# Optimization experiments

Hardware: AMD Instinct MI355X
Metric: run time of the kernel (lower is better)

The kernel has to match this reference:

```python
import math
import jax, jax.numpy as jnp
from jax import lax

D_MODEL = 1024
BATCH = 8
SEQ = 4096
DEPTH = 2

CTX_LEN = 256
GRID_W = 64
Q_BLOCK = 128
ROPE_BASE = 10000.0
EPS = 1e-6

GQA_HEADS = 8
GQA_KV_HEADS = 2
GQA_HEAD_DIM = 64
MLA_HEADS = 8
MLA_Q_RANK = 256
MLA_KV_RANK = 128
MLA_NOPE_DIM = 64
MLA_ROPE_DIM = 32
MLA_V_DIM = 64
ATTN_WIDTH = GQA_HEADS * GQA_HEAD_DIM + MLA_HEADS * MLA_V_DIM
ATTN_SPLITS = (GQA_HEADS * GQA_HEAD_DIM, GQA_KV_HEADS * GQA_HEAD_DIM, GQA_KV_HEADS * GQA_HEAD_DIM,
               MLA_Q_RANK, MLA_KV_RANK, MLA_ROPE_DIM, ATTN_WIDTH)
ATTN_IN = (GQA_HEADS + 2 * GQA_KV_HEADS) * GQA_HEAD_DIM + MLA_Q_RANK + MLA_KV_RANK + MLA_ROPE_DIM + ATTN_WIDTH
HY_WIDTH = D_MODEL
HY_ORDER = 2
HY_SHORT = 3
HY_BANDS = 16
HY_EMB = 1 + 2 * HY_BANDS
HY_FFN = 64
HY_FAST_DECAY = 0.3
HY_SLOW_DECAY = 1.5
HY_DECAY_TARGET = 1e-2


def _f32(a):
    return a.astype(jnp.float32)


def split_cols(p, sizes):
    out, start = [], 0
    for n in sizes:
        out.append(p[..., start:start + n])
        start += n
    return out


def rms_norm(x, w):
    xf = _f32(x)
    y = xf * lax.rsqrt(jnp.mean(xf * xf, axis=-1, keepdims=True) + EPS)
    return (y * _f32(w)).astype(x.dtype)


def modulate(x, norm_w, shift, scale):
    return rms_norm(x, norm_w) * (1 + scale) + shift


def axial_rope_tables(n_tokens, rot_dim):
    n_rows = n_tokens // GRID_W
    rows = jnp.repeat(jnp.arange(n_rows, dtype=jnp.int32), GRID_W)
    cols = jnp.tile(jnp.arange(GRID_W, dtype=jnp.int32), n_rows)
    quarter = rot_dim // 4
    inv_freq = ROPE_BASE ** (-jnp.arange(quarter, dtype=jnp.float32) / quarter)
    ang_r = _f32(rows)[:, None] * inv_freq
    ang_c = _f32(cols)[:, None] * inv_freq
    return (jnp.cos(ang_r), jnp.sin(ang_r), jnp.cos(ang_c), jnp.sin(ang_c))


def rotate_pairs(x, cos, sin):
    a, b = jnp.split(x, 2, axis=-1)
    return jnp.concatenate([a * cos - b * sin, b * cos + a * sin], axis=-1)


def apply_axial_rope(x, tables):
    cr, sr, cc, sc = (t[:, None, :].astype(x.dtype) for t in tables)
    xr, xc = jnp.split(x, 2, axis=-1)
    return jnp.concatenate([rotate_pairs(xr, cr, sr), rotate_pairs(xc, cc, sc)], axis=-1)


def block_attention(q, k, v, scale):
    B, Lq, Hkv, G, d = q.shape
    nb = Lq // Q_BLOCK
    kf, vf = _f32(k), _f32(v)
    qb = jnp.moveaxis(q.reshape(B, nb, Q_BLOCK, Hkv, G, d), 1, 0)

    def one_block(qi):
        s = jnp.einsum("bqhgd,bkhd->bhgqk", _f32(qi), kf) * scale
        p = jax.nn.softmax(s, axis=-1)
        return jnp.einsum("bhgqk,bkhe->bqhge", p, vf)

    o = lax.map(one_block, qb)
    return jnp.moveaxis(o, 0, 1).reshape(B, Lq, Hkv * G, v.shape[-1]).astype(v.dtype)


def attn_project(h, w_in, q_norm_w, k_norm_w, cq_norm_w, ckv_norm_w, w_uq, w_ukv, rope_a, rope_m):
    B, L, _ = h.shape
    q_a, k_a, v_a, c_q, c_kv, k_pe, gate = split_cols(h @ w_in, ATTN_SPLITS)
    q_a = rms_norm(q_a.reshape(B, L, GQA_HEADS, GQA_HEAD_DIM), q_norm_w)
    k_a = rms_norm(k_a.reshape(B, L, GQA_KV_HEADS, GQA_HEAD_DIM), k_norm_w)
    v_a = v_a.reshape(B, L, GQA_KV_HEADS, GQA_HEAD_DIM)
    q_m = (rms_norm(c_q, cq_norm_w) @ w_uq).reshape(B, L, MLA_HEADS, MLA_NOPE_DIM + MLA_ROPE_DIM)
    kv_m = (rms_norm(c_kv, ckv_norm_w) @ w_ukv).reshape(B, L, MLA_HEADS, MLA_NOPE_DIM + MLA_V_DIM)
    q_nope, q_pe = q_m[..., :MLA_NOPE_DIM], q_m[..., MLA_NOPE_DIM:]
    k_nope, v_m = kv_m[..., :MLA_NOPE_DIM], kv_m[..., MLA_NOPE_DIM:]
    k_pe = k_pe.reshape(B, L, 1, MLA_ROPE_DIM)
    if rope_a is not None:
        q_a = apply_axial_rope(q_a, rope_a)
        k_a = apply_axial_rope(k_a, rope_a)
        q_pe = apply_axial_rope(q_pe, rope_m)
        k_pe = apply_axial_rope(k_pe, rope_m)
    q_m = jnp.concatenate([q_nope, q_pe], axis=-1)
    k_m = jnp.concatenate([k_nope, jnp.broadcast_to(k_pe, (B, L, MLA_HEADS, MLA_ROPE_DIM))], axis=-1)
    return q_a, k_a, v_a, q_m, k_m, v_m, gate


def attn_mixer(h_lat, h_ctx, w_in, q_norm_w, k_norm_w, cq_norm_w, ckv_norm_w, w_uq, w_ukv, w_out, with_ctx_out):
    L = h_lat.shape[1]
    rope_a = axial_rope_tables(L, GQA_HEAD_DIM)
    rope_m = axial_rope_tables(L, MLA_ROPE_DIM)
    lq_a, lk_a, lv_a, lq_m, lk_m, lv_m, l_gate = attn_project(
        h_lat, w_in, q_norm_w, k_norm_w, cq_norm_w, ckv_norm_w, w_uq, w_ukv, rope_a, rope_m)
    cq_a, ck_a, cv_a, cq_m, ck_m, cv_m, c_gate = attn_project(
        h_ctx, w_in, q_norm_w, k_norm_w, cq_norm_w, ckv_norm_w, w_uq, w_ukv, None, None)

    def mix(q_a, q_m, gate, k_a, v_a, k_m, v_m):
        B, Lq = q_a.shape[:2]
        o_a = block_attention(q_a.reshape(B, Lq, GQA_KV_HEADS, GQA_HEADS // GQA_KV_HEADS, GQA_HEAD_DIM),
                              k_a, v_a, GQA_HEAD_DIM ** -0.5)
        o_m = block_attention(q_m[:, :, :, None, :], k_m, v_m, (MLA_NOPE_DIM + MLA_ROPE_DIM) ** -0.5)
        o = jnp.concatenate([o_a.reshape(B, Lq, -1), o_m.reshape(B, Lq, -1)], axis=-1)
        return (o * jax.nn.silu(gate)) @ w_out

    y_lat = mix(lq_a, lq_m, l_gate,
                jnp.concatenate([ck_a, lk_a], axis=1), jnp.concatenate([cv_a, lv_a], axis=1),
                jnp.concatenate([ck_m, lk_m], axis=1), jnp.concatenate([cv_m, lv_m], axis=1))
    y_ctx = mix(cq_a, cq_m, c_gate, ck_a, cv_a, ck_m, cv_m) if with_ctx_out else None
    return y_lat, y_ctx


def hyena_filters(L, w1, b1, w2, b2, w3, b3, freq):
    t = jnp.linspace(0.0, 1.0, L, dtype=jnp.float32)[:, None]
    w = (2.0 * math.pi / L) * jnp.arange(L, dtype=jnp.float32)[:, None]
    bands = jnp.linspace(1e-4, HY_BANDS - 1, HY_BANDS, dtype=jnp.float32)
    emb = jnp.concatenate([t, jnp.cos(w * bands), -jnp.sin(w * bands)], axis=-1)
    hid = jnp.sin(_f32(freq) * (emb @ _f32(w1) + _f32(b1)))
    hid = jnp.sin(_f32(freq) * (hid @ _f32(w2) + _f32(b2)))
    h = (hid @ _f32(w3) + _f32(b3)).reshape(L, HY_ORDER, 2, HY_WIDTH)
    max_decay = math.log(HY_DECAY_TARGET) / HY_FAST_DECAY
    min_decay = math.log(HY_DECAY_TARGET) / HY_SLOW_DECAY
    deltas = jnp.linspace(min_decay, max_decay, HY_WIDTH, dtype=jnp.float32)
    h = h * jnp.exp(-t * jnp.abs(deltas))[:, None, None, :]
    fwd, bwd = h[:, :, 0], h[:, :, 1]
    kern = jnp.concatenate([fwd, jnp.zeros((1, HY_ORDER, HY_WIDTH), jnp.float32), bwd[:0:-1]], axis=0)
    kern = kern / jnp.sum(jnp.abs(kern), axis=0, keepdims=True)
    return jnp.fft.rfft(kern, axis=0)


def long_conv(u, k_f, skip):
    L = u.shape[1]
    uf = _f32(u)
    y = jnp.fft.irfft(jnp.fft.rfft(uf, n=2 * L, axis=1) * k_f, n=2 * L, axis=1)[:, :L]
    return (y + uf * _f32(skip)).astype(u.dtype)


def short_conv(u, w, b):
    L = u.shape[1]
    pad = HY_SHORT // 2
    up = jnp.pad(u, ((0, 0), (pad, pad), (0, 0)))
    return sum(up[:, j:j + L] * w[j] for j in range(HY_SHORT)) + b


def hyena_mixer(h, w_in, conv_w, conv_b, f_w1, f_b1, f_w2, f_b2, f_w3, f_b3, freq, skip, w_out):
    L = h.shape[1]
    p = h @ w_in
    u = short_conv(p[..., :(HY_ORDER + 1) * HY_WIDTH], conv_w, conv_b)
    gate = p[..., (HY_ORDER + 1) * HY_WIDTH:]
    parts = jnp.split(u, HY_ORDER + 1, axis=-1)
    k_f = hyena_filters(L, f_w1, f_b1, f_w2, f_b2, f_w3, f_b3, freq)
    z = parts[0]
    for o in range(HY_ORDER):
        z = parts[o + 1] * long_conv(z, k_f[:, o], skip[o])
    return (z * jax.nn.silu(gate)) @ w_out


def setup_inputs(seed: int = 0) -> dict:
    key = jax.random.key(seed)
    ks = jax.random.split(key, 32)
    n_attn = (DEPTH + 1) // 2
    n_hy = DEPTH // 2
    f32 = jnp.float32

    def nrm(k, shape, fan_in):
        return jax.random.normal(k, shape, f32) * fan_in ** -0.5

    def gain(k, shape):
        return 1.0 + 0.05 * jax.random.normal(k, shape, f32)

    def small(k, shape, s=0.02):
        return s * jax.random.normal(k, shape, f32)

    return {
        "x": jax.random.normal(ks[0], (BATCH, SEQ, D_MODEL), f32),
        "c": jax.random.normal(ks[1], (BATCH, D_MODEL), f32),
        "ctx": jax.random.normal(ks[2], (BATCH, CTX_LEN, D_MODEL), f32),
        "c_ctx": jax.random.normal(ks[3], (D_MODEL,), f32),
        "ada_w": nrm(ks[4], (DEPTH, D_MODEL, 3 * D_MODEL), D_MODEL),
        "ada_b": small(ks[5], (DEPTH, 3 * D_MODEL)),
        "norm_w": gain(ks[6], (DEPTH, D_MODEL)),
        "attn_w_in": nrm(ks[7], (n_attn, D_MODEL, ATTN_IN), D_MODEL),
        "attn_q_norm": gain(ks[8], (n_attn, GQA_HEAD_DIM)),
        "attn_k_norm": gain(ks[9], (n_attn, GQA_HEAD_DIM)),
        "mla_q_norm": gain(ks[10], (n_attn, MLA_Q_RANK)),
        "mla_kv_norm": gain(ks[11], (n_attn, MLA_KV_RANK)),
        "mla_w_uq": nrm(ks[12], (n_attn, MLA_Q_RANK, MLA_HEADS * (MLA_NOPE_DIM + MLA_ROPE_DIM)), MLA_Q_RANK),
        "mla_w_ukv": nrm(ks[13], (n_attn, MLA_KV_RANK, MLA_HEADS * (MLA_NOPE_DIM + MLA_V_DIM)), MLA_KV_RANK),
        "attn_w_out": nrm(ks[14], (n_attn, ATTN_WIDTH, D_MODEL), ATTN_WIDTH),
        "hy_w_in": nrm(ks[15], (n_hy, D_MODEL, (HY_ORDER + 2) * HY_WIDTH), D_MODEL),
        "hy_conv_w": nrm(ks[16], (n_hy, HY_SHORT, (HY_ORDER + 1) * HY_WIDTH), HY_SHORT),
        "hy_conv_b": small(ks[17], (n_hy, (HY_ORDER + 1) * HY_WIDTH)),
        "hy_ffn_w1": nrm(ks[18], (n_hy, HY_EMB, HY_FFN), HY_EMB),
        "hy_ffn_b1": small(ks[19], (n_hy, HY_FFN), 0.1),
        "hy_ffn_w2": nrm(ks[20], (n_hy, HY_FFN, HY_FFN), HY_FFN),
        "hy_ffn_b2": small(ks[21], (n_hy, HY_FFN), 0.1),
        "hy_ffn_w3": nrm(ks[22], (n_hy, HY_FFN, HY_ORDER * 2 * HY_WIDTH), HY_FFN),
        "hy_ffn_b3": small(ks[23], (n_hy, HY_ORDER * 2 * HY_WIDTH), 0.1),
        "hy_freq": gain(ks[24], (n_hy, HY_FFN)),
        "hy_skip": small(ks[25], (n_hy, HY_ORDER, HY_WIDTH), 0.1),
        "hy_w_out": nrm(ks[26], (n_hy, HY_WIDTH, D_MODEL), HY_WIDTH),
        "final_norm_w": gain(ks[27], (D_MODEL,)),
    }


def reference(x, c, ctx, c_ctx, ada_w, ada_b, norm_w, attn_w_in, attn_q_norm, attn_k_norm,
              mla_q_norm, mla_kv_norm, mla_w_uq, mla_w_ukv, attn_w_out, hy_w_in, hy_conv_w, hy_conv_b,
              hy_ffn_w1, hy_ffn_b1, hy_ffn_w2, hy_ffn_b2, hy_ffn_w3, hy_ffn_b3, hy_freq, hy_skip,
              hy_w_out, final_norm_w):
    last_attn = (DEPTH - 1) - ((DEPTH - 1) % 2)
    s_lat = jax.nn.silu(c)
# ... rest of the reference not shown
```

## Files before the change

### kernel.hip

```cpp
#include <hip/hip_runtime.h>
#include <hip/hip_cooperative_groups.h>
#include <cstdio>
#include <cstdint>
namespace cg = cooperative_groups;

#ifndef MK_LAUNCHES
#define MK_LAUNCHES 1
#endif

#ifndef PROBE_REPEAT
#define PROBE_REPEAT -1
#endif
#ifndef DBG_SKIP
#define DBG_SKIP 0
#endif
#define DEV __device__ __forceinline__
typedef unsigned short bf16_t;
typedef short bf16x8 __attribute__((ext_vector_type(8)));
typedef short s16x4 __attribute__((ext_vector_type(4)));
typedef float f32x16 __attribute__((ext_vector_type(16)));
typedef float f32x4 __attribute__((ext_vector_type(4)));
typedef float f32x2 __attribute__((ext_vector_type(2)));
typedef unsigned u32x4 __attribute__((ext_vector_type(4)));
typedef unsigned u32x2 __attribute__((ext_vector_type(2)));
// ... 208 lines not shown
    DEV void operator()(int i0, int j0, const f32x16& a, int l31, int hi) const {
        const int t = j0 + l31; const float tn = (float)t * (1.0f / 4095.0f);
        const float dmin = -3.0701134573253945f, dmax = -15.350567286626973f;
#pragma unroll
        for (int r = 0; r < 16; ++r) {
            const int n = i0 + crow(r, hi); const int c = n & 1023, od = n >> 10, o = od >> 1, dir = od & 1;
            const float delta = fabsf(dmin + (float)c * ((dmax - dmin) / 1023.0f));
            const float v = (a[r] + b3[n]) * __expf(-tn * delta);
            bf16_t* g = GR + ((size_t)(o * 1024 + c)) * 8192;
            if (dir == 0) g[4096 - t] = f2bf(v);
            else { if (t == 0) g[0] = 0; else g[4096 + t] = f2bf(v); }
        }
    }
};
DEV void filt_sums(const Params& p) {
    const int wid = TID() >> 6, lane = TID() & 63; bf16_t* GR = (bf16_t*)(p.ws + WS_GR); float* ssum = (float*)(p.ws + WS_SSUM);
    for (int row = blockIdx.x * 8 + wid; row < 2048; row += gridDim.x * 8) {
        bf16_t* g = GR + (size_t)row * 8192; float s = 0.f;
        u32x4 w[16];
#pragma unroll
        for (int j = 0; j < 16; ++j) w[j] = *(const u32x4*)(g + (j * 64 + lane) * 8);
#pragma unroll
        for (int j = 0; j < 16; ++j) { float v[8]; unpack8(w[j], v);
            if (j == 0 && lane == 0) v[0] = 0.f;
#pragma unroll
            for (int e = 0; e < 8; ++e) s += fabsf(v[e]); }
        s = wave_sum(s);
        if (lane == 0) ssum[row] = s;
    }
}

namespace pg8 {
#define PG8_LAS __attribute__((address_space(3)))
typedef short bf16x8 __attribute__((ext_vector_type(8)));
typedef float f32x4 __attribute__((ext_vector_type(4)));
typedef unsigned u32x4 __attribute__((ext_vector_type(4)));
constexpr int BM = 256, BK = 64, HALF = 128, HTB = HALF * BK * 2  , STAGE_BYTES = 8 * HTB, NXCD = 8, WGM = 8;

__host__ __device__ __forceinline__ int lds_byte(int r, int c) { const int st = (r >> 4) * 2 + (c >> 5), rr = r & 15, cc = c & 31, ob = rr * 64 + cc * 2; return st * 1024 + (ob ^ (((ob >> 9) & 1) << 5)); }
__host__ __device__ __forceinline__ void stage_rc(int b, int& R, int& C) { const int st = b / 1024, sb = b % 1024, swz = sb ^ (((sb >> 9) & 1) << 5); R = (st >> 1) * 16 + swz / 64; C = (st & 1) * 32 + (swz % 64) / 2; }
__host__ __device__ __forceinline__ int perm32(int rho) { const int n = rho >> 4, i = rho & 15; return 8 * (i >> 2) + 4 * n + (i & 3); }

struct Unit { int pm, pn; };
struct Gemm { const bf16_t* A; const bf16_t* Bt; int M, N, K; };

struct StaticOrder {
    int nM, nN, nwg, G, c;
    __host__ __device__ void init(int M, int N, int G_, int c_) { nM = M / BM; nN = N / BM; nwg = nM * nN; G = G_; c = c_; }
    __host__ __device__ bool next(int i, Unit& u) const {
        const long L = (long)i * G + c; if (L >= nwg) return false;
        int wgid = (int)L; { const int q = nwg / NXCD, r = nwg % NXCD, xcd = wgid % NXCD, off = wgid / NXCD; wgid = (xcd < r ? xcd * (q + 1) : r * (q + 1) + (xcd - r) * q) + off; }
        const int nig = WGM * nN, gid = wgid / nig, fm = gid * WGM, gsz = (nM - fm) < WGM ? (nM - fm) : WGM;
        u.pm = fm + ((wgid % nig) % gsz); u.pn = (wgid % nig) / gsz; return true;
    }
    __device__ __forceinline__ void a_ready(const Unit&) const {}
    __device__ __forceinline__ void done(const Unit&) const {}
};

__device__ __forceinline__ unsigned cvt_pk_bf16(float lo, float hi) { unsigned r; asm volatile("v_cvt_pk_bf16_f32 %0, %1, %2" : "=v"(r) : "v"(lo), "v"(hi)); return r; }
typedef float f32x2 __attribute__((ext_vector_type(2)));

struct EpiBf16 {
    static constexpr bool PERM = true, AFTER_DRAIN = false;
    bf16_t* O; size_t ldc; int split_cols; size_t split_stride;
    __device__ __forceinline__ void operator()(const f32x4 (&acc)[2][2][4][2], const Unit& u, int wr, int wc, int fr, int fq) const {
        const int row0 = u.pm * BM + wr * 64 + fr; int colt = u.pn * BM; bf16_t* base = O;
        if (split_cols) { const int t = colt / split_cols; base += (size_t)t * split_stride; colt -= t * split_cols; }
        const int col0 = colt + wc * 32 + 8 * fq;
#pragma unroll
        for (int ai = 0; ai < 2; ++ai)
#pragma unroll
            for (int m = 0; m < 4; ++m) { bf16_t* rowp = base + (size_t)(row0 + ai * HALF + m * 16) * ldc + col0;
#pragma unroll
                for (int bj = 0; bj < 2; ++bj) { const f32x4 v0 = acc[ai][bj][m][0], v1 = acc[ai][bj][m][1];
                    u32x4 w; w.x = cvt_pk_bf16(v0[0], v0[1]); w.y = cvt_pk_bf16(v0[2], v0[3]); w.z = cvt_pk_bf16(v1[0], v1[1]); w.w = cvt_pk_bf16(v1[2], v1[3]);
                    *(u32x4*)(rowp + bj * HALF) = w; } }
    }
};

struct EpiUkvPg {
    static constexpr bool PERM = true, AFTER_DRAIN = false;
    bf16_t* KM; bf16_t* VM;
    __device__ __forceinline__ void operator()(const f32x4 (&acc)[2][2][4][2], const Unit& u, int wr, int wc, int fr, int fq) const {
        asm volatile("" : "+v"(fr), "+v"(fq));
        const int row0 = u.pm * BM + wr * 64 + fr; const int e0 = 32 * wc + 8 * fq;
        const bool isk = (wc < 2);
        bf16_t* base = isk ? KM + (size_t)row0 * 768 + 2 * u.pn * 96 + e0 : VM + (size_t)row0 * 512 + 2 * u.pn * 64 + (e0 - 64);
        const int ld = isk ? 768 : 512, hs = isk ? 96 : 64;
#pragma unroll
        for (int ai = 0; ai < 2; ++ai)
#pragma unroll
            for (int m = 0; m < 4; ++m)
#pragma unroll
                for (int bj = 0; bj < 2; ++bj) { const f32x4 v0 = acc[ai][bj][m][0], v1 = acc[ai][bj][m][1];
                    u32x4 w; w.x = cvt_pk_bf16(v0[0], v0[1]); w.y = cvt_pk_bf16(v0[2], v0[3]); w.z = cvt_pk_bf16(v1[0], v1[1]); w.w = cvt_pk_bf16(v1[2], v1[3]);
                    *(u32x4*)(base + (ai * HALF + m * 16) * ld + bj * hs) = w; }
    }
};
struct EpiUqPg {
    static constexpr bool PERM = true, AFTER_DRAIN = false;
    bf16_t* QM; const float* cos32; const float* sin32; float sc;
    __device__ __forceinline__ void operator()(const f32x4 (&acc)[2][2][4][2], const Unit& u, int wr, int wc, int fr, int fq) const {
        asm volatile("" : "+v"(fr), "+v"(fq));
        const int row0 = u.pm * BM + wr * 64 + fr;
        bf16_t* base = QM + (size_t)row0 * 768 + u.pn * BM + 32 * wc + 8 * fq;
        const int g0 = 8 * u.pn + wc;
        const bool sgn = (fq & 1) != 0;
#pragma unroll
        for (int bj = 0; bj < 2; ++bj) { const bool pe = (((g0 + 4 * bj) % 3) == 2);
#pragma unroll
            for (int ai = 0; ai < 2; ++ai)
#pragma unroll
                for (int m = 0; m < 4; ++m) { const int rr = ai * HALF + m * 16; u32x4 w;
#pragma unroll
                    for (int n = 0; n < 2; ++n) { f32x4 v = acc[ai][bj][m][n];
                        if (pe) { f32x4 o;
#pragma unroll
                            for (int e = 0; e < 4; ++e) o[e] = __shfl_xor(v[e], 16);
                            const int l = (row0 + rr) & 4095, pos = (fq < 2) ? (l >> 6) : (l & 63);
                            const f32x4 cv = *(const f32x4*)(cos32 + pos * 8 + 4 * n), sv = *(const f32x4*)(sin32 + pos * 8 + 4 * n);
                            v = sgn ? (v * cv + o * sv) : (v * cv - o * sv); }
                        v = v * sc;
                        if (n == 0) { w.x = cvt_pk_bf16(v[0], v[1]); w.y = cvt_pk_bf16(v[2], v[3]); } else { w.z = cvt_pk_bf16(v[0], v[1]); w.w = cvt_pk_bf16(v[2], v[3]); } }
                    *(u32x4*)(base + rr * 768 + bj * HALF) = w;
                    asm volatile("" ::: "memory"); } }
    }
};
struct EpiResF32 {
    static constexpr bool PERM = false, AFTER_DRAIN = false;
    const float* base; float* out; const float* mod; float gmul;
    __device__ __forceinline__ void operator()(const f32x4 (&acc)[2][2][4][2], const Unit& u, int wr, int wc, int fr, int fq) const {
        const int row0 = u.pm * BM + wr * 64 + fr, col0 = u.pn * BM + wc * 32 + 4 * fq, b = (u.pm * BM) >> 12;
        f32x4 g[2][2];
#pragma unroll
        for (int bj = 0; bj < 2; ++bj)
#pragma unroll
            for (int n = 0; n < 2; ++n) g[bj][n] = *(const f32x4*)(mod + b * 3072 + 2048 + col0 + bj * HALF + n * 16) * gmul;
#pragma unroll
        for (int ai = 0; ai < 2; ++ai) {
            f32x4 pre[4][2][2];
#pragma unroll
            for (int m = 0; m < 4; ++m) { const size_t off = (size_t)(row0 + ai * HALF + m * 16) * 1024 + col0;
#pragma unroll
                for (int bj = 0; bj < 2; ++bj)
#pragma unroll
                    for (int n = 0; n < 2; ++n) pre[m][bj][n] = *(const f32x4*)(base + off + bj * HALF + n * 16); }
#pragma unroll
            for (int m = 0; m < 4; ++m) { const size_t off = (size_t)(row0 + ai * HALF + m * 16) * 1024 + col0;
#pragma unroll
                for (int bj = 0; bj < 2; ++bj)
#pragma unroll
                    for (int n = 0; n < 2; ++n) *(f32x4*)(out + off + bj * HALF + n * 16) = pre[m][bj][n] + g[bj][n] * acc[ai][bj][m][n]; }
        }
    }
};
template <class Epi, class Sched, bool ALIGN_EPI = false, bool SP2 = false>
__device__ __forceinline__ void gemm_phase(PG8_LAS unsigned char* lds, const Gemm g, const Sched& S, const Epi& E) {
    int tid_ = TID(); asm volatile("" : "+v"(tid_));
    const int tid = tid_, wid = __builtin_amdgcn_readfirstlane(tid >> 6), lane = tid & 63, wr = wid >> 2, wc = wid & 3, fr = lane & 15, fq = lane >> 4;
    const int K = g.K, nt = K / BK;
    unsigned voffA[2], voffB[2];
#pragma unroll
    for (int i = 0; i < 2; ++i) { int R, C; stage_rc(tid * 16 + i * 8192, R, C); const int Rb = Epi::PERM ? ((R & ~31) + perm32(R & 31)) : R;
        voffA[i] = (unsigned)(R * K + C) * 2u; voffB[i] = (unsigned)(Rb * K + C) * 2u; }
    const size_t kstep = (size_t)(BK * 2);
    const size_t hstep = (size_t)HALF * K * 2;
    const size_t tstep = 2 * hstep;
    const unsigned ldsw = (unsigned)wid * 1024u;
    const int aoff = lds_byte(wr * 64 + fr, fq * 8), boff = lds_byte(wc * 32 + fr, fq * 8);
#define PG8_SA(b, h) (((b) * 2 + (h)) * HTB)
#define PG8_SB(b, h) ((4 + (b) * 2 + (h)) * HTB)
#define PG8_STAGE(bufoff, gbase, voff) do { _Pragma("unroll") for (int _i = 0; _i < 2; ++_i) \
        __builtin_amdgcn_global_load_lds((const unsigned*)((const char*)(gbase) + (voff)[_i]), (PG8_LAS unsigned*)(lds + (bufoff) + ldsw + _i * 8192), 16, 0, 0); } while (0)
#define PG8_LDA(dst, b, h) do { _Pragma("unroll") for (int m = 0; m < 4; ++m) _Pragma("unroll") for (int k = 0; k < 2; ++k) dst[m][k] = *(const PG8_LAS bf16x8*)(lds + PG8_SA(b, h) + aoff + m * 2048 + k * 1024); } while (0)
#define PG8_LDB(dst, b, h) do { _Pragma("unroll") for (int n = 0; n < 2; ++n) _Pragma("unroll") for (int k = 0; k < 2; ++k) dst[n][k] = *(const PG8_LAS bf16x8*)(lds + PG8_SB(b, h) + boff + n * 2048 + k * 1024); } while (0)
#define PG8_MMA(ai, bj, At, Bt) do { __builtin_amdgcn_s_setprio(1); _Pragma("unroll") for (int m = 0; m < 4; ++m) _Pragma("unroll") for (int n = 0; n < 2; ++n) _Pragma("unroll") for (int k = 0; k < 2; ++k) \
        acc[ai][bj][m][n] = __builtin_amdgcn_mfma_f32_16x16x32_bf16(Bt[n][k], At[m][k], acc[ai][bj][m][n], 0, 0, 0); __builtin_amdgcn_s_setprio(0); } while (0)
#define PG8_WAIT_V(n) asm volatile("s_waitcnt vmcnt(" #n ")" ::: "memory")
#define PG8_WAIT_L(n) asm volatile("s_waitcnt lgkmcnt(" #n ")" ::: "memory")
#define PG8_BAR __builtin_amdgcn_s_barrier()
#define PG8_SCHED __builtin_amdgcn_sched_barrier(0)
    Unit cur, nxt; int ui = 0;
    if (!S.next(0, cur)) return;
    f32x4 acc[2][2][4][2];
#pragma unroll
    for (int a = 0; a < 2; ++a)
// ... 709 lines not shown
        const int ch1 = ch + 1 < 1024 ? ch + 1 : ch; const u32x4 t = *(const u32x4*)(gr + ch1 * 8); f.b[rnd] = (ch + 1 < 1024) ? t : (u32x4){0u, 0u, 0u, 0u}; }
}
DEV void filt_store(char* lds, const FiltRegs& f, int tid) {
#pragma unroll
    for (int rnd = 0; rnd < 2; ++rnd) { const int ch = tid + rnd * 512; const u32x4 a = f.a[rnd], bq = f.b[rnd];
        const unsigned w[8] = {a.x, a.y, a.z, a.w, bq.x, bq.y, bq.z, bq.w};
        char* fp = lds + CV_UB + ch * 16;
        *(u32x4*)(fp) = a;
        u32x4 c1, c2, c3;
        c1.x = __builtin_amdgcn_alignbit(w[1], w[0], 16); c1.y = __builtin_amdgcn_alignbit(w[2], w[1], 16); c1.z = __builtin_amdgcn_alignbit(w[3], w[2], 16); c1.w = __builtin_amdgcn_alignbit(w[4], w[3], 16);
        c2 = (u32x4){w[1], w[2], w[3], w[4]};
        c3.x = __builtin_amdgcn_alignbit(w[2], w[1], 16); c3.y = __builtin_amdgcn_alignbit(w[3], w[2], 16); c3.z = __builtin_amdgcn_alignbit(w[4], w[3], 16); c3.w = __builtin_amdgcn_alignbit(w[5], w[4], 16);
        *(u32x4*)(fp + CV_FS) = c1; *(u32x4*)(fp + 2 * CV_FS) = c2; *(u32x4*)(fp + 3 * CV_FS) = c3; }
}
#define CV_T(k) (64 * (4 * (2 * wid + ((k) >> 3)) + (l31 >> 3)) + 32 * (((k) >> 2) & 1) + 8 * ((k) & 3) + 4 * hi)
#define CV_LANE_IDS() int tid = TID(); asm volatile("" : "+v"(tid));   \
    const int lane = tid & 63, wid = __builtin_amdgcn_readfirstlane(tid >> 6), l31 = lane & 31, hi = lane >> 5, eb = l31 & 7; (void)eb; (void)hi; (void)wid
DEV void conv_stage_load(char* lds, const Params& p, int c) {
    CV_LANE_IDS();
    const bf16_t* PT = (const bf16_t*)(p.ws + WS_PT); const bf16_t* GR = (const bf16_t*)(p.ws + WS_GR);
    FiltRegs f0; filt_load(f0, GR + (size_t)c * 8192, tid);
    Raw3 ru[16];
#pragma unroll
    for (int k = 0; k < 16; ++k) { const int i = tid + k * 512, b = i >> 10, t = (i & 1023) * 4; ru[k] = ld_raw3(PT + ((size_t)(b * 4096 + c)) * 4096, t); }
    for (int i = tid; i < 8 * 98; i += 512) { const int b = i / 98, j = i % 98;
        const int e = (j < 48) ? j * 4 : (CV_PADL + SEQ + (j - 48) * 4); *(u32x2*)(lds + b * CV_RS + e * 2) = (u32x2){0u, 0u}; }
    const float w0 = p.conv_w[c], w1 = p.conv_w[3072 + c], w2 = p.conv_w[6144 + c], bias = p.conv_b[c];
#pragma unroll
    for (int k = 0; k < 16; ++k) { const int i = tid + k * 512, b = i >> 10, t = (i & 1023) * 4; float u[4]; sconv_raw(ru[k], w0, w1, w2, bias, u);
        u32x2 w; w.x = pk2(u[0], u[1]); w.y = pk2(u[2], u[3]); *(u32x2*)(lds + b * CV_RS + (CV_PADL + t) * 2) = w; }
    filt_store(lds, f0, tid);
}
DEV void conv_stage_epi0(char* lds, const Params& p, int c, const f32x16 (&acc)[2][2]) {
    CV_LANE_IDS();
    const bf16_t* PT = (const bf16_t*)(p.ws + WS_PT); const bf16_t* GR = (const bf16_t*)(p.ws + WS_GR); const float* ssum = (const float*)(p.ws + WS_SSUM);
    FiltRegs f1; filt_load(f1, GR + (size_t)(1024 + c) * 8192, tid);
    const bf16_t* px1 = PT + ((size_t)(eb * 4096 + 1024 + c)) * 4096;
    Raw3 r1[16];
#pragma unroll
    for (int k = 0; k < 16; ++k) r1[k] = ld_raw3(px1, CV_T(k));
    const float a0 = p.conv_w[1024 + c], a1 = p.conv_w[3072 + 1024 + c], a2 = p.conv_w[6144 + 1024 + c], ab = p.conv_b[1024 + c];
    const float invs = 1.0f / ssum[c], sk = p.skip[c];
#pragma unroll
    for (int k = 0; k < 16; ++k) { const int n = k >> 3, mt = (k >> 2) & 1, g = k & 3; const int t = CV_T(k);
        float x1[4]; sconv_raw(r1[k], a0, a1, a2, ab, x1);
        char* up = lds + eb * CV_RS + (CV_PADL + t) * 2; const u32x2 vw = *(const u32x2*)up;
        const float z0 = x1[0] * (acc[n][mt][4 * g] * invs + sk * lo_bf(vw.x)), z1 = x1[1] * (acc[n][mt][4 * g + 1] * invs + sk * hi_bf(vw.x));
        const float z2 = x1[2] * (acc[n][mt][4 * g + 2] * invs + sk * lo_bf(vw.y)), z3 = x1[3] * (acc[n][mt][4 * g + 3] * invs + sk * hi_bf(vw.y));
        u32x2 w; w.x = pk2(z0, z1); w.y = pk2(z2, z3); *(u32x2*)up = w; }
    filt_store(lds, f1, tid);
}
DEV void conv_stage_epi1(char* lds, const Params& p, int c, const f32x16 (&acc)[2][2]) {
    CV_LANE_IDS();
    const bf16_t* PT = (const bf16_t*)(p.ws + WS_PT); const float* ssum = (const float*)(p.ws + WS_SSUM); bf16_t* OG2 = (bf16_t*)(p.ws + WS_OG2);
    const bf16_t* px2 = PT + ((size_t)(eb * 4096 + 2048 + c)) * 4096; const bf16_t* pg = PT + ((size_t)(eb * 4096 + 3072 + c)) * 4096;
    Raw3 r2[16]; u32x2 rg[16];
#pragma unroll
    for (int k = 0; k < 16; ++k) { r2[k] = ld_raw3(px2, CV_T(k)); rg[k] = *(const u32x2*)(pg + CV_T(k)); }
    const float b0 = p.conv_w[2048 + c], b1 = p.conv_w[3072 + 2048 + c], b2 = p.conv_w[6144 + 2048 + c], bb = p.conv_b[2048 + c];
    const float invs = 1.0f / ssum[1024 + c], sk = p.skip[1024 + c];
#pragma unroll
    for (int k = 0; k < 16; ++k) { const int n = k >> 3, mt = (k >> 2) & 1, g = k & 3; const int t = CV_T(k);
        float x2[4]; sconv_raw(r2[k], b0, b1, b2, bb, x2);
        const u32x2 zw = *(const u32x2*)(lds + eb * CV_RS + (CV_PADL + t) * 2);
        const float y0 = x2[0] * silu(lo_bf(rg[k].x)) * (acc[n][mt][4 * g] * invs + sk * lo_bf(zw.x)), y1 = x2[1] * silu(hi_bf(rg[k].x)) * (acc[n][mt][4 * g + 1] * invs + sk * hi_bf(zw.x));
        const float y2 = x2[2] * silu(lo_bf(rg[k].y)) * (acc[n][mt][4 * g + 2] * invs + sk * lo_bf(zw.y)), y3 = x2[3] * silu(hi_bf(rg[k].y)) * (acc[n][mt][4 * g + 3] * invs + sk * hi_bf(zw.y));
        u32x2 w; w.x = pk2(y0, y1); w.y = pk2(y2, y3); *(u32x2*)(OG2 + ((size_t)(eb * 1024 + c)) * 4096 + t) = w; }
}
DEV void conv_stage_mfma(const char* lds, f32x16 (&acc)[2][2]) { CV_LANE_IDS(); conv_mfma_loop(lds, acc, wid, lane); }
DEV void conv_unit2(char* lds, const Params& p, int c) {
    conv_stage_load(lds, p, c);
    __syncthreads();
    f32x16 acc[2][2];
    conv_stage_mfma(lds, acc);
    __syncthreads();
    conv_stage_epi0(lds, p, c, acc);
    __syncthreads();
    conv_stage_mfma(lds, acc);
    conv_stage_epi1(lds, p, c, acc);
    __syncthreads();
}
#undef CV_T
#undef CV_LANE_IDS

#define XB_TMO      128
#define XB_XCNT(j)  (256  + 64 * (j))
#define XB_XSUB(j)  (1280 + 64 * (j))
#define XB_XGEN(j)  (2304 + 64 * (j))
#define XB_TOP      3328
#define XB_TOPGEN   3392
#define XCD_BAR_WORDS 3456
#define XB_SPIN_CAP (1u << 20)
DEV unsigned xb_ld(unsigned* p) { return __hip_atomic_load(p, __ATOMIC_RELAXED, __HIP_MEMORY_SCOPE_AGENT); }
DEV unsigned xb_add(unsigned* p, unsigned v) { return __hip_atomic_fetch_add(p, v, __ATOMIC_RELAXED, __HIP_MEMORY_SCOPE_AGENT); }
DEV unsigned xb_xcc_id() { return (unsigned)__builtin_amdgcn_s_getreg((3 << 11) | 20) & 0xFu; }
#define XB_SPIN(cond, bar) do { unsigned _sp = 0; while (cond) { __builtin_amdgcn_s_sleep(1); \
    if ((++_sp & 255u) == 0u) { if (xb_ld(&(bar)[XB_TMO])) break; if (_sp > XB_SPIN_CAP) { atomicAdd(&(bar)[XB_TMO], 1u); break; } } } } while (0)
struct XcdBarrier { unsigned* bar; unsigned x; volatile LAS unsigned* st; };
DEV XcdBarrier xcd_barrier_post(unsigned* bar, volatile LAS unsigned* st) {
    XcdBarrier b; b.bar = bar; b.x = xb_xcc_id(); b.st = st;
    if (TID() == 0) (void)xb_add(&bar[XB_XCNT(b.x)], 1u);
    return b;
}
DEV void xcd_barrier_complete(unsigned* bar, unsigned x, unsigned& nloc, unsigned& nx) {
    const unsigned G = gridDim.x * gridDim.y * gridDim.z;
    unsigned sum, cnt, mine, sp = 0u;
    for (;;) {
        sum = 0u; cnt = 0u; mine = 0u;
#pragma unroll
        for (unsigned j = 0; j < 16; ++j) { const unsigned c = xb_ld(&bar[XB_XCNT(j)]); sum += c; cnt += (c > 0u) ? 1u : 0u; mine = (j == x) ? c : mine; }
        if (sum == G) break;
        __builtin_amdgcn_s_sleep(1);
        if ((++sp & 255u) == 0u) { if (xb_ld(&bar[XB_TMO])) break; if (sp > XB_SPIN_CAP) { atomicAdd(&bar[XB_TMO], 1u); break; } }
    }
    nloc = mine > 0u ? mine : 1u; nx = cnt > 0u ? cnt : 1u;
}
DEV void xcd_barrier(const XcdBarrier& b) {
    asm volatile("s_waitcnt vmcnt(0)" ::: "memory");
    __syncthreads();
    if (TID() == 0) {
        unsigned* bar = b.bar;
        __builtin_amdgcn_s_waitcnt(0);
        unsigned nloc = b.st[0], nx = b.st[1];
        if (nloc == 0u) { xcd_barrier_complete(bar, b.x, nloc, nx); b.st[0] = nloc; b.st[1] = nx; }
        const unsigned old = xb_add(&bar[XB_XSUB(b.x)], 1u);
        const unsigned gen = old / nloc;
        if (old + 1u == (gen + 1u) * nloc) {
            __builtin_amdgcn_fence(__ATOMIC_RELEASE, "agent");
            asm volatile("s_waitcnt vmcnt(0)" ::: "memory");
            const unsigned og = xb_add(&bar[XB_TOP], 1u);
            const unsigned tg = og / nx;
            if (og + 1u == (tg + 1u) * nx) xb_add(&bar[XB_TOPGEN], 1u);
            else XB_SPIN(xb_ld(&bar[XB_TOPGEN]) == tg, bar);
            __builtin_amdgcn_fence(__ATOMIC_ACQUIRE, "agent");
            xb_add(&bar[XB_XGEN(b.x)], 1u);
            asm volatile("s_waitcnt vmcnt(0)" ::: "memory");
        } else {
            XB_SPIN(xb_ld(&bar[XB_XGEN(b.x)]) == gen, bar);
            __builtin_amdgcn_fence(__ATOMIC_ACQUIRE, "agent");
            asm volatile("s_waitcnt vmcnt(0)" ::: "memory");
        }
    }
    __syncthreads();
}

constexpr int NPHASE = 12;
__global__ void __launch_bounds__(512) fwd_kernel(Params p) {
    char* lds = lds_dyn;
    char* ws = p.ws;
    volatile LAS unsigned* bst = (volatile LAS unsigned*)(LAS char*)(lds + LDS_BYTES - 64);
    { const int t0 = threadIdx.x;
        if (t0 < 16) bst[t0] = 0u;
        if ((t0 & 63) == 0) *(volatile LAS int*)(LAS char*)(lds + LDS_WTAB + 4 * hw_slot()) = t0 >> 6; }
    __syncthreads();
    if (MK_LAUNCHES == 1) (void)xcd_barrier_post((unsigned*)(ws + WS_CTL), bst);
    if (MK_LAUNCHES == 1 && p.ph_hi > NPHASE) cg::this_grid().sync();
#define SEAM(k) do { if (MK_LAUNCHES == 1 && (k) + 1 < p.ph_hi) { XcdBarrier xb_; xb_.bar = (unsigned*)(p.ws + WS_CTL); xb_.x = xb_xcc_id(); xb_.st = (volatile LAS unsigned*)(LAS char*)(lds + LDS_BYTES - 64); xcd_barrier(xb_); } } while (0)
#ifndef PHASE_MASK
#define PHASE_MASK 0xFFF
#endif
#define IN(k) (((PHASE_MASK >> (k)) & 1) && p.ph_lo <= (k) && (k) < p.ph_hi)
#define REP(k) for (int rep_ = 0; rep_ < ((PROBE_REPEAT == (k)) ? 2 : 1); ++rep_)
    if (IN(0)) { REP(0) phase_prep(lds, p); SEAM(0); }
    if (IN(1)) {
        for (int rep_ = 0; rep_ < ((PROBE_REPEAT == 21) ? 2 : 1); ++rep_) {
        const bool dummy = (PROBE_REPEAT == 21 && rep_ == 0);
        EpiFilt ef{(bf16_t*)(ws + (dummy ? WS_PRAW : WS_GR)), p.f_b3};
        gemm_phase<false, EpiFilt>(lds, (const bf16_t*)(ws + WS_W3), 64, (const bf16_t*)(ws + WS_HID2), 64, 4096, 4096, 64, ef); }
        REP(1) phase_norm0(p); SEAM(1); }
    if (IN(2)) {
        REP(2) { pg8::Gemm g{(const bf16_t*)(ws + WS_H0), (const bf16_t*)(ws + WS_WIN), NALL, AINP, DM}; pg8::StaticOrder S; S.init(NALL, AINP, (int)gridDim.x, (int)blockIdx.x);
            pg8::EpiBf16 E{(bf16_t*)(ws + WS_PRAW), (size_t)AINP, 0, 0};
            pg8::gemm_phase<pg8::EpiBf16, pg8::StaticOrder, true, true>((PG8_LAS unsigned char*)lds, g, S, E); }
        SEAM(2); }
    if (IN(3)) { filt_sums(p); REP(3) phase_post(p); SEAM(3); }
    if (IN(4)) {
        const float* rp = (const float*)(ws + WS_ROPE);
        REP(4) {
        { pg8::Gemm g{(const bf16_t*)(ws + WS_CQN), (const bf16_t*)(ws + WS_WUQ), NTOK, 768, 256}; pg8::StaticOrder S; S.init(NTOK, 768, (int)gridDim.x, (int)blockIdx.x);
            pg8::EpiUqPg E{(bf16_t*)(ws + WS_QM), rp + 2048, rp + 2560, QSC_M};
            pg8::gemm_phase<pg8::EpiUqPg, pg8::StaticOrder, true, true>((PG8_LAS unsigned char*)lds, g, S, E); }
        int opq_ = 0; asm volatile("" : "+s"(opq_));
        if (opq_ == 0) { pg8::Gemm g{(const bf16_t*)(ws + WS_CKVN), (const bf16_t*)(ws + WS_WUKV), NALL, 1024, 128}; pg8::StaticOrder S; S.init(NALL, 1024, (int)gridDim.x, (int)blockIdx.x);
            pg8::EpiUkvPg E{(bf16_t*)(ws + WS2_KM), (bf16_t*)(ws + WS2_VM)};
            pg8::gemm_phase<pg8::EpiUkvPg, pg8::StaticOrder, true, true>((PG8_LAS unsigned char*)lds, g, S, E); } }
        SEAM(4); }
    if (IN(5)) { REP(5) phase_attn(lds, p); SEAM(5); }
    if (IN(6)) {
        REP(6) { pg8::Gemm g{(const bf16_t*)(ws + WS2_OG), (const bf16_t*)(ws + WS_WOUT), NTOK, DM, DM}; pg8::StaticOrder S; S.init(NTOK, DM, (int)gridDim.x, (int)blockIdx.x);
            pg8::EpiResF32 E{p.x, p.out, (const float*)(ws + WS_MOD0), (DBG_SKIP & 1) ? 0.f : 1.f};
            pg8::gemm_phase<pg8::EpiResF32, pg8::StaticOrder, true, true>((PG8_LAS unsigned char*)lds, g, S, E); }
        SEAM(6); }
    if (IN(7)) { REP(7) phase_norm1(p); SEAM(7); }
    if (IN(8)) {
        REP(8) { pg8::Gemm g{(const bf16_t*)(ws + WS_HWIN), (const bf16_t*)(ws + WS_H1), 4096, NTOK, DM}; pg8::StaticOrder S; S.init(4096, NTOK, (int)gridDim.x, (int)blockIdx.x);
            pg8::EpiBf16 E{(bf16_t*)(ws + WS_PT), (size_t)4096, 4096, (size_t)4096 * 4096};
            pg8::gemm_phase<pg8::EpiBf16, pg8::StaticOrder, true, true>((PG8_LAS unsigned char*)lds, g, S, E); }
        SEAM(8); }
    if (IN(9)) { REP(9) for (int c = blockIdx.x; c < 1024; c += gridDim.x) conv_unit2(lds, p, c); SEAM(9); }
    if (IN(10)) {
        REP(10) {
        EpiRes e{p.out, (PROBE_REPEAT == 10 && rep_ == 0) ? (float*)(ws + WS_PT) : p.out, (const float*)(ws + WS_MOD1), (DBG_SKIP & 2) ? 0.f : 1.f};
        const bf16_t* OG2 = (const bf16_t*)(ws + WS_OG2); const bf16_t* W = (const bf16_t*)(ws + WS_HWOUT);
        const int nt = (NTOK / 256) * (DM / 128);
        for (int t = blockIdx.x; t < nt; t += gridDim.x) { const int ti = t / 8, tj = t % 8; const int b = ti >> 4, l0 = (ti & 15) * 256;
            gemm_tile<true, EpiRes>(lds, OG2 + (size_t)b * 1024 * 4096 + l0, 4096, W + (size_t)tj * 128 * DM, DM, DM, e, ti * 256, tj * 128); }
        }
        SEAM(10); }
    if (IN(11)) { phase_final(p); }
#undef SEAM
#undef IN
}

extern "C" void kernel_launch(void* const* d_in, const int* in_sizes, int n_in, void* d_out, int out_size, void* d_ws, size_t ws_size, hipStream_t stream) {
    static int grid = 0;
    if (grid == 0) {
        if (n_in != 28 || out_size != NTOK * DM || ws_size < WS_END) { fprintf(stderr, "kernel_launch: unexpected shapes n_in %d out %d ws %zu\n", n_in, out_size, ws_size); grid = -1; return; }
        int dev = 0, cus = 0, per_cu = 0;
        hipGetDevice(&dev); hipDeviceGetAttribute(&cus, hipDeviceAttributeMultiprocessorCount, dev);
        if (hipFuncSetAttribute((const void*)fwd_kernel, hipFuncAttributeMaxDynamicSharedMemorySize, LDS_BYTES) != hipSuccess) { fprintf(stderr, "hipFuncSetAttribute failed\n"); grid = -1; return; }
        hipOccupancyMaxActiveBlocksPerMultiprocessor(&per_cu, (const void*)fwd_kernel, 512, LDS_BYTES);
        if (per_cu < 1) { fprintf(stderr, "occupancy query says %d\n", per_cu); per_cu = 1; }
        grid = cus * 1;
        (void)hipGetLastError();
    }
    if (grid < 0) return;
    Params p{};
    const float** pp = (const float**)&p;
    for (int i = 0; i < 28; ++i) pp[i] = (const float*)d_in[i];
    p.out = (float*)d_out; p.ws = (char*)d_ws;
#if MK_LAUNCHES == 1
    if (hipMemsetAsync((char*)d_ws + WS_CTL, 0, CTL_BYTES, stream) != hipSuccess) { fprintf(stderr, "memset failed\n"); return; }
    p.ph_lo = 0; p.ph_hi = NPHASE;
    void* args[] = {&p};
    hipError_t e = hipLaunchCooperativeKernel((const void*)fwd_kernel, dim3(grid), dim3(512), args, LDS_BYTES, stream);
    if (e != hipSuccess) fprintf(stderr, "cooperative launch failed: %s (grid %d)\n", hipGetErrorString(e), grid);
#else
    for (int k = 0; k < NPHASE; ++k) { p.ph_lo = k; p.ph_hi = k + 1; hipLaunchKernelGGL(fwd_kernel, dim3(grid), dim3(512), LDS_BYTES, stream, p); }
#endif
}
```

Before: 2.424 ms.

## Replace MFMA Toeplitz Hyena long convolution with in-LDS FFT convolution

Phase 9 stops computing the bidirectional Hyena long convolution as MFMA tiles and uses an 8192-point FFT convolution per channel. The FFT is done in LDS with radix-16 passes and precomputed twiddles, and two batch rows are packed into one complex transform. The short conv, skip term and gating are fused into the epilogue, with an fp32 scratch buffer per block in the workspace. The aim is to replace O(L^2) conv work with O(L log L), at the cost of fp32 FFT precision and heavy LDS and register use. A small extra change recomputes fr/fq from the lane id in two GEMM epilogues.

```diff
diff --git a/kernel.hip b/kernel.hip
--- a/kernel.hip
+++ b/kernel.hip
@@ -314,7 +314,7 @@
     static constexpr bool PERM = true, AFTER_DRAIN = false;
     bf16_t* KM; bf16_t* VM;
     __device__ __forceinline__ void operator()(const f32x4 (&acc)[2][2][4][2], const Unit& u, int wr, int wc, int fr, int fq) const {
-        asm volatile("" : "+v"(fr), "+v"(fq));
+        { const int ln = lane_id(); fr = ln & 15; fq = ln >> 4; }
         const int row0 = u.pm * BM + wr * 64 + fr; const int e0 = 32 * wc + 8 * fq;
         const bool isk = (wc < 2);
         bf16_t* base = isk ? KM + (size_t)row0 * 768 + 2 * u.pn * 96 + e0 : VM + (size_t)row0 * 512 + 2 * u.pn * 64 + (e0 - 64);
@@ -333,7 +333,7 @@
     static constexpr bool PERM = true, AFTER_DRAIN = false;
     bf16_t* QM; const float* cos32; const float* sin32; float sc;
     __device__ __forceinline__ void operator()(const f32x4 (&acc)[2][2][4][2], const Unit& u, int wr, int wc, int fr, int fq) const {
-        asm volatile("" : "+v"(fr), "+v"(fq));
+        { const int ln = lane_id(); fr = ln & 15; fq = ln >> 4; }
         const int row0 = u.pm * BM + wr * 64 + fr;
         bf16_t* base = QM + (size_t)row0 * 768 + u.pn * BM + 32 * wc + 8 * fq;
         const int g0 = 8 * u.pn + wc;
@@ -1209,6 +1209,170 @@
 }
 #undef CV_T
 #undef CV_LANE_IDS
+
+struct cf { float x, y; };
+DEV cf cadd(cf a, cf b) { return cf{a.x + b.x, a.y + b.y}; }
+DEV cf csub(cf a, cf b) { return cf{a.x - b.x, a.y - b.y}; }
+DEV cf cmul(cf a, cf b) { return cf{a.x * b.x - a.y * b.y, a.x * b.y + a.y * b.x}; }
+template <int M> DEV cf mulw16(cf a) {
+    if constexpr (M == 0) return a;
+    else if constexpr (M == 4) return cf{a.y, -a.x};
+    else if constexpr (M == 2) return cf{(a.x + a.y) * 0.70710678118654752f, (a.y - a.x) * 0.70710678118654752f};
+    else if constexpr (M == 6) return cf{(a.y - a.x) * 0.70710678118654752f, -(a.x + a.y) * 0.70710678118654752f};
+    else { constexpr float c = (M == 1) ? 0.92387953251128674f : (M == 3) ? 0.38268343236508977f : (M == 5) ? -0.38268343236508977f : -0.92387953251128674f;
+           constexpr float sn = (M == 1) ? -0.38268343236508977f : (M == 3) ? -0.92387953251128674f : (M == 5) ? -0.92387953251128674f : -0.38268343236508977f;
+           return cf{a.x * c - a.y * sn, a.x * sn + a.y * c}; }
+}
+template <int HALF, int BLK, int J> DEV void dif_bfly(cf (&v)[16]) { const cf a = v[BLK + J], b = v[BLK + J + HALF]; v[BLK + J] = cadd(a, b); v[BLK + J + HALF] = mulw16<J * (8 / HALF)>(csub(a, b)); }
+DEV void dft16(cf (&v)[16]) {
+#define B8(j) dif_bfly<8, 0, j>(v)
+    B8(0); B8(1); B8(2); B8(3); B8(4); B8(5); B8(6); B8(7);
+#undef B8
+#define B4(b, j) dif_bfly<4, b, j>(v)
+    B4(0, 0); B4(0, 1); B4(0, 2); B4(0, 3); B4(8, 0); B4(8, 1); B4(8, 2); B4(8, 3);
+#undef B4
+#define B2(b, j) dif_bfly<2, b, j>(v)
+    B2(0, 0); B2(0, 1); B2(4, 0); B2(4, 1); B2(8, 0); B2(8, 1); B2(12, 0); B2(12, 1);
+#undef B2
+#define B1(b) dif_bfly<1, b, 0>(v)
+    B1(0); B1(2); B1(4); B1(6); B1(8); B1(10); B1(12); B1(14);
+#undef B1
+}
+#define FFT_BR4(k) ((((k) & 1) << 3) | (((k) & 2) << 1) | (((k) & 4) >> 1) | (((k) & 8) >> 3))
+constexpr int FF_BUF = (8192 + 512) * 8;
+DEV int ffp(int idx) { return (idx + (idx >> 4)) * 8; }
+struct FftTw { cf t3[16]; };
+constexpr int FF_T2 = 2 * FF_BUF;
+DEV void fft_twiddles(FftTw& T, char* lds, int tid) {
+    if (tid < 240) { const int k = tid / 15, r = tid % 15 + 1; float sn, cs; sincospif(-(float)(k * r) * (1.0f / 128.0f), &sn, &cs); *(cf*)(lds + FF_T2 + tid * 8) = cf{cs, sn}; }
+    __syncthreads();
+    { const int i3 = tid & 255, h = tid >> 8; float sn, cs; sincospif(-(float)i3 * (1.0f / 4096.0f), &sn, &cs); const cf w1 = cf{cs, sn}; const cf w2 = cmul(w1, w1);
+        cf t = h ? w1 : cf{1.f, 0.f};
+#pragma unroll
+        for (int sx = 0; sx < 16; ++sx) { T.t3[sx] = t; t = cmul(t, w2); } }
+}
+DEV void fft_pass23(char* A, char* B, const char* tw2, int tid, const FftTw& T) {
+    asm volatile("" : "+v"(tid));
+    cf v[16];
+    {
+        const int i = tid, k = i & 15;
+        { const char* rb = A + ffp(i);
+#pragma unroll
+        for (int r = 0; r < 16; ++r) v[r] = *(const cf*)(rb + 4352 * r); }
+#pragma unroll
+        for (int r = 1; r < 16; ++r) v[r] = cmul(v[r], *(const cf*)(tw2 + k * 120 + (r - 1) * 8));
+        dft16(v);
+        const int j = ((i >> 4) << 8) + k;
+        { char* wb = B + (j + 16 * (i >> 4)) * 8;
+#pragma unroll
+        for (int r = 0; r < 16; ++r) *(cf*)(wb + 136 * r) = v[FFT_BR4(r)]; }
+        __syncthreads();
+    }
+    {
+        const int i3 = tid & 255, h = tid >> 8;
+        const char* rb3 = B + ffp(i3) + 2176 * h;
+#pragma unroll
+        for (int sx = 0; sx < 16; ++sx) v[sx] = *(const cf*)(rb3 + 4352 * sx);
+#pragma unroll
+        for (int sx = 0; sx < 16; ++sx) v[sx] = cmul(v[sx], T.t3[sx]);
+        dft16(v);
+        if (h) {
+            const float c32[16] = {1.f, 0.98078528040323043f, 0.92387953251128674f, 0.83146961230254524f, 0.70710678118654752f, 0.55557023301960218f, 0.38268343236508977f, 0.19509032201612825f,
+                                   0.f, -0.19509032201612825f, -0.38268343236508977f, -0.55557023301960218f, -0.70710678118654752f, -0.83146961230254524f, -0.92387953251128674f, -0.98078528040323043f};
+            const float s32[16] = {0.f, -0.19509032201612825f, -0.38268343236508977f, -0.55557023301960218f, -0.70710678118654752f, -0.83146961230254524f, -0.92387953251128674f, -0.98078528040323043f,
+                                   -1.f, -0.98078528040323043f, -0.92387953251128674f, -0.83146961230254524f, -0.70710678118654752f, -0.55557023301960218f, -0.38268343236508977f, -0.19509032201612825f};
+#pragma unroll
+            for (int m = 0; m < 16; ++m) { const cf x = v[FFT_BR4(m)]; v[FFT_BR4(m)] = cf{x.x * c32[m] - x.y * s32[m], x.x * s32[m] + x.y * c32[m]}; }
+        }
+        { char* wb3 = A + ffp(i3) + 34816 * h;
+#pragma unroll
+        for (int m = 0; m < 16; ++m) *(cf*)(wb3 + 2176 * m) = v[FFT_BR4(m)]; }
+        __syncthreads();
+    }
+}
+DEV void fft_pass1_store(char* D, cf (&v)[16], int tid) {
+    dft16(v);
+    { char* wb = D + 136 * tid;
+#pragma unroll
+    for (int r = 0; r < 16; ++r) *(cf*)(wb + 8 * r) = v[FFT_BR4(r)]; }
+    __syncthreads();
+}
+constexpr size_t WS_CVIN = WS_H1;
+DEV void fftconv_unit(char* lds, const Params& p, int c, const FftTw& T) {
+    int tid = TID(); asm volatile("" : "+v"(tid));
+    char* D0 = lds; char* D1 = lds + FF_BUF;
+    const bf16_t* PT = (const bf16_t*)(p.ws + WS_PT); const bf16_t* GR = (const bf16_t*)(p.ws + WS_GR); const float* ssum = (const float*)(p.ws + WS_SSUM);
+    bf16_t* OG2 = (bf16_t*)(p.ws + WS_OG2); float* IN = (float*)(p.ws + WS_CVIN) + (size_t)blockIdx.x * (8 * 4096);
+    { const float w0 = p.conv_w[c], w1 = p.conv_w[3072 + c], w2 = p.conv_w[6144 + c], bias = p.conv_b[c];
+#pragma unroll 2
+        for (int k = 0; k < 8; ++k) { const int i = tid + k * 512, b = i >> 9, n0 = (i & 511) * 8;
+            const bf16_t* px = PT + ((size_t)(b * 4096 + c)) * 4096;
+            float q[10]; { const u32x4 m = *(const u32x4*)(px + n0); unpack8(m, q + 1); q[0] = (n0 > 0) ? bf2f(px[n0 - 1]) : 0.f; q[9] = (n0 + 8 < SEQ) ? bf2f(px[n0 + 8]) : 0.f; }
+            f32x4 o0, o1;
+#pragma unroll
+            for (int e = 0; e < 4; ++e) { o0[e] = w0 * q[e] + w1 * q[e + 1] + w2 * q[e + 2] + bias; o1[e] = w0 * q[e + 4] + w1 * q[e + 5] + w2 * q[e + 6] + bias; }
+            *(f32x4*)(IN + b * 4096 + n0) = o0; *(f32x4*)(IN + b * 4096 + n0 + 4) = o1; } }
+    __syncthreads();
+#pragma unroll 1
+    for (int o = 0; o < 2; ++o) {
+        cf KS[16];
+        asm volatile("" : "+v"(tid));
+        { const bf16_t* g = GR + (size_t)(o * 1024 + c) * 8192; const float invs = 1.0f / ssum[o * 1024 + c];
+            cf v[16];
+#pragma unroll
+            for (int r = 0; r < 16; ++r) { const int n = tid + 512 * r; v[r] = cf{bf2f(g[(12288 - n) & 8191]) * invs, 0.f}; }
+            fft_pass1_store(D0, v, tid);
+            fft_pass23(D0, D1, lds + FF_T2, tid, T);
+#pragma unroll
+            for (int q = 0; q < 8; ++q) { const cf a = *(const cf*)(D0 + ffp(tid) + 4352 * q), b = *(const cf*)(D0 + ffp(tid) + 4352 * q + 34816); KS[q] = cadd(a, b); KS[q + 8] = csub(a, b); }
+            __syncthreads(); }
+        const float sk = p.skip[o * 1024 + c];
+        const int part = (o == 0) ? 1024 : 2048;
+        const float w0 = p.conv_w[part + c], w1 = p.conv_w[3072 + part + c], w2 = p.conv_w[6144 + part + c], bias = p.conv_b[part + c];
+#pragma unroll 1
+        for (int pr = 0; pr < 4; ++pr) {
+            asm volatile("" : "+v"(tid));
+            const float* ina = IN + (2 * pr) * 4096; const float* inb = ina + 4096;
+            {
+                cf v[16];
+#pragma unroll
+                for (int r = 0; r < 8; ++r) v[r] = cf{ina[tid + 512 * r], inb[tid + 512 * r]};
+#pragma unroll
+                for (int r = 8; r < 16; ++r) v[r] = cf{0.f, 0.f};
+                fft_pass1_store(D0, v, tid);
+                fft_pass23(D0, D1, lds + FF_T2, tid, T);
+            }
+            {
+                cf v[16];
+#pragma unroll
+                for (int q = 0; q < 8; ++q) { const cf a = *(const cf*)(D0 + ffp(tid) + 4352 * q), b = *(const cf*)(D0 + ffp(tid) + 4352 * q + 34816);
+                    const cf x0 = cmul(cadd(a, b), KS[q]), x1 = cmul(csub(a, b), KS[q + 8]);
+                    v[q] = cf{x0.x, -x0.y}; v[q + 8] = cf{x1.x, -x1.y}; }
+                fft_pass1_store(D1, v, tid);
+                fft_pass23(D1, D0, lds + FF_T2, tid, T);
+            }
+            {
+                const int n0 = 8 * tid; float ya[8], yb[8];
+#pragma unroll
+                for (int e = 0; e < 8; ++e) { const cf a = *(const cf*)(D1 + 64 * tid + 8 * (tid >> 1) + 8 * e), b = *(const cf*)(D1 + 64 * tid + 8 * (tid >> 1) + 8 * e + 34816); ya[e] = (a.x + b.x) * (1.0f / 8192.0f); yb[e] = -(a.y + b.y) * (1.0f / 8192.0f); }
+#pragma unroll
+                for (int hb = 0; hb < 2; ++hb) { const int b = 2 * pr + hb; float* inp = IN + b * 4096 + n0; const float* yy = hb ? yb : ya;
+                    const bf16_t* px = PT + ((size_t)(b * 4096 + part + c)) * 4096;
+                    float q[10]; { const u32x4 m = *(const u32x4*)(px + n0); unpack8(m, q + 1); q[0] = (n0 > 0) ? bf2f(px[n0 - 1]) : 0.f; q[9] = (n0 + 8 < SEQ) ? bf2f(px[n0 + 8]) : 0.f; }
+                    const f32x4 u0 = *(const f32x4*)inp, u1 = *(const f32x4*)(inp + 4); const float uu[8] = {u0.x, u0.y, u0.z, u0.w, u1.x, u1.y, u1.z, u1.w};
+                    float z[8];
+#pragma unroll
+                    for (int e = 0; e < 8; ++e) { const float xc = w0 * q[e] + w1 * q[e + 1] + w2 * q[e + 2] + bias; z[e] = xc * (yy[e] + sk * uu[e]); }
+                    if (o == 0) { *(f32x4*)inp = (f32x4){z[0], z[1], z[2], z[3]}; *(f32x4*)(inp + 4) = (f32x4){z[4], z[5], z[6], z[7]}; }
+                    else { float gg[8]; unpack8(*(const u32x4*)(PT + ((size_t)(b * 4096 + 3072 + c)) * 4096 + n0), gg);
+#pragma unroll
+                        for (int e = 0; e < 8; ++e) z[e] *= silu(gg[e]);
+                        *(u32x4*)(OG2 + ((size_t)(b * 1024 + c)) * 4096 + n0) = pack8(z); } }
+            }
+        }
+        __syncthreads();
+    }
+}
 
 #define XB_TMO      128
 #define XB_XCNT(j)  (256  + 64 * (j))
@@ -1324,7 +1488,7 @@
             pg8::EpiBf16 E{(bf16_t*)(ws + WS_PT), (size_t)4096, 4096, (size_t)4096 * 4096};
             pg8::gemm_phase<pg8::EpiBf16, pg8::StaticOrder, true, true>((PG8_LAS unsigned char*)lds, g, S, E); }
         SEAM(8); }
-    if (IN(9)) { REP(9) for (int c = blockIdx.x; c < 1024; c += gridDim.x) conv_unit2(lds, p, c); SEAM(9); }
+    if (IN(9)) { FftTw T; fft_twiddles(T, lds, TID()); REP(9) for (int c = blockIdx.x; c < 1024; c += gridDim.x) fftconv_unit(lds, p, c, T); SEAM(9); }
     if (IN(10)) {
         REP(10) {
         EpiRes e{p.out, (PROBE_REPEAT == 10 && rep_ == 0) ? (float*)(ws + WS_PT) : p.out, (const float*)(ws + WS_MOD1), (DBG_SKIP & 2) ? 0.f : 1.f};
```

Result: faster. 2.312 ms (-4.6%).
